# Kernel optimization log

Hardware: AMD Instinct MI355X
Metric: run time of the kernel (lower is better)

The kernel has to match this reference:

```python
import math
import jax, jax.numpy as jnp
from jax import lax
import numpy as np

D_MODEL = 2048
BATCH = 4
SEQ = 2048
DEPTH = 2

MIX_W = 1024
CONV_W = 3
CONV_CH = MIX_W
S5_CH = MIX_W
S5_GROUP = 16
S5_GROUPS = S5_CH // S5_GROUP
S5_STATE = 64
SB_HEADS = 8
SB_BLOCK = 128
GLA_HEADS = 4
GLA_DK = MIX_W // 2 // GLA_HEADS
GLA_DV = MIX_W // GLA_HEADS
GLA_RANK = 16
GLA_TAU = 16.0
GLA_CHUNK = 16
D_FF = ((-(-8 * D_MODEL // 3)) + 255) // 256 * 256
DEEPNORM_ALPHA = (2.0 * DEPTH) ** 0.25
DEEPNORM_BETA = (8.0 * DEPTH) ** -0.25
IN_SPLITS = (CONV_CH, CONV_CH, CONV_CH,
             S5_CH,
             MIX_W, MIX_W, MIX_W,
             GLA_HEADS * GLA_DK, GLA_HEADS * GLA_DK,
             GLA_HEADS * GLA_DV, GLA_HEADS * GLA_DV,
             GLA_RANK,
             D_MODEL, D_MODEL, D_MODEL, D_MODEL)
IN_WIDTH = sum(IN_SPLITS)


def _layer_norm(x, eps=1e-5):
    x32 = x.astype(jnp.float32)
    mu = jnp.mean(x32, axis=-1, keepdims=True)
    var = jnp.mean(jnp.square(x32 - mu), axis=-1, keepdims=True)
    return ((x32 - mu) * lax.rsqrt(var + eps)).astype(x.dtype)


def _short_conv(b_gate, c_gate, x_in, conv_w):
    h = c_gate * x_in
    y = lax.conv_general_dilated(h, conv_w[:, None, :].astype(h.dtype), (1,), [(CONV_W - 1, 0)],
                                 dimension_numbers=('NWC', 'WIO', 'NWC'),
                                 feature_group_count=h.shape[-1])
    return b_gate * y


def _s5(u, lam_re, lam_im, b_re, b_im, c_re, c_im, d_skip, log_dt):
    f32 = jnp.float32
    bsz, seq, _ = u.shape
    u32 = u.astype(f32)
    ug = u32.reshape(bsz, seq, S5_GROUPS, S5_GROUP)
    lr, li = lam_re.astype(f32), lam_im.astype(f32)
    dt = jnp.exp(log_dt.astype(f32))[:, None]
    mag = jnp.exp(lr * dt)
    ang = li * dt
    ab_re, ab_im = mag * jnp.cos(ang), mag * jnp.sin(ang)
    den = lr * lr + li * li
    nr, ni = ab_re - 1.0, ab_im
    f_re = (nr * lr + ni * li) / den
    f_im = (ni * lr - nr * li) / den
    br, bi = b_re.astype(f32), b_im.astype(f32)
    bb_re = f_re[..., None] * br - f_im[..., None] * bi
    bb_im = f_re[..., None] * bi + f_im[..., None] * br
    xr = jnp.einsum('blgh,gph->blgp', ug, bb_re)
    xi = jnp.einsum('blgh,gph->blgp', ug, bb_im)
    a_re = jnp.broadcast_to(ab_re, xr.shape)
    a_im = jnp.broadcast_to(ab_im, xr.shape)

    def combine(e1, e2):
        a1r, a1i, b1r, b1i = e1
        a2r, a2i, b2r, b2i = e2
        return (a1r * a2r - a1i * a2i,
                a1r * a2i + a1i * a2r,
                a2r * b1r - a2i * b1i + b2r,
                a2r * b1i + a2i * b1r + b2i)

    _, _, sr, si = lax.associative_scan(combine, (a_re, a_im, xr, xi), axis=1)
    y = (jnp.einsum('blgp,ghp->blgh', sr, c_re.astype(f32))
         - jnp.einsum('blgp,ghp->blgh', si, c_im.astype(f32)))
    y = y.reshape(bsz, seq, S5_CH) + d_skip.astype(f32) * u32
    return y.astype(u.dtype)


def _stick_breaking(q, k, v):
    bsz, seq, nh, dh = q.shape
    q = q * dh ** -0.5
    outs = []
    for i in range(seq // SB_BLOCK):
        t0 = i * SB_BLOCK
        kv_len = t0 + SB_BLOCK
        q_blk = q[:, t0:kv_len]
        k_blk, v_blk = k[:, :kv_len], v[:, :kv_len]
        z = jnp.einsum('bthd,bshd->bhts', q_blk, k_blk).astype(jnp.float32)
        t_pos = t0 + jnp.arange(SB_BLOCK)[:, None]
        s_pos = jnp.arange(kv_len)[None, :]
        mask = s_pos < t_pos
        log_beta = jax.nn.log_sigmoid(z)
        log_1m = jnp.where(mask, jax.nn.log_sigmoid(-z), 0.0)
        tail = lax.cumsum(log_1m, axis=3, reverse=True) - log_1m
        w = jnp.where(mask, jnp.exp(log_beta + tail), 0.0)
        outs.append(jnp.einsum('bhts,bshd->bthd', w.astype(v.dtype), v_blk))
    return jnp.concatenate(outs, axis=1)


def _gla_chunked(q, k, v, log_a):
    f32 = jnp.float32
    bsz, seq, nh, dk = q.shape
    dv = v.shape[-1]
    n = seq // GLA_CHUNK

    def chunks(t):
        return t.astype(f32).reshape(bsz, n, GLA_CHUNK, nh, t.shape[-1]).transpose(0, 3, 1, 2, 4)

    qc = chunks(q) * dk ** -0.5
    kc, vc, la = chunks(k), chunks(v), chunks(log_a)
    b = jnp.cumsum(la, axis=3)
    causal = jnp.tril(jnp.ones((GLA_CHUNK, GLA_CHUNK), bool))
    diff = b[:, :, :, :, None, :] - b[:, :, :, None, :, :]
    decay = jnp.exp(jnp.where(causal[:, :, None], diff, -jnp.inf))
    scores = jnp.einsum('bhntk,bhnsk,bhntsk->bhnts', qc, kc, decay)
    o_intra = jnp.einsum('bhnts,bhnsv->bhntv', scores, vc)
    b_end = b[:, :, :, -1:, :]
    q_dec = qc * jnp.exp(b)
    k_dec = kc * jnp.exp(b_end - b)
    a_end = jnp.exp(b_end[:, :, :, 0, :])

    def step(state, inp):
        q_n, k_n, v_n, a_n = inp
        o_n = jnp.einsum('bhtk,bhkv->bhtv', q_n, state)
        state = a_n[..., None] * state + jnp.einsum('bhsk,bhsv->bhkv', k_n, v_n)
        return state, o_n

    xs = (jnp.moveaxis(q_dec, 2, 0), jnp.moveaxis(k_dec, 2, 0),
          jnp.moveaxis(vc, 2, 0), jnp.moveaxis(a_end, 2, 0))
    s0 = jnp.zeros((bsz, nh, dk, dv), f32)
    _, o_inter = lax.scan(step, s0, xs)
    o = o_intra + jnp.moveaxis(o_inter, 0, 2)
    return o.transpose(0, 2, 3, 1, 4).reshape(bsz, seq, nh, dv).astype(q.dtype)


def _hybrid_mixer(h, w_in, conv_w, w_conv_out, lam_re, lam_im, b_re, b_im, c_re, c_im, d_skip,
                  log_dt, w_s5_val, w_s5_gate, w_sb_out, gla_w_gate, gla_b_gate, gla_norm_g,
                  w_gla_out, w_o):
    bsz, seq, _ = h.shape
    proj = h @ w_in
    split_at = np.cumsum(IN_SPLITS)[:-1].tolist()
    (cv_b, cv_c, cv_x, s5_u, sb_q, sb_k, sb_v, gl_q, gl_k, gl_v, gl_r, gl_lr,
     g_conv, g_s5, g_sb, g_gla) = jnp.split(proj, split_at, axis=-1)

    def heads(t, nh):
        return t.reshape(bsz, seq, nh, -1)

    y_conv = _short_conv(cv_b, cv_c, cv_x, conv_w) @ w_conv_out
    s = jax.nn.gelu(_s5(s5_u, lam_re, lam_im, b_re, b_im, c_re, c_im, d_skip, log_dt))
    y_s5 = (s @ w_s5_val) * jax.nn.sigmoid(s @ w_s5_gate)
    o_sb = _stick_breaking(heads(sb_q, SB_HEADS), heads(sb_k, SB_HEADS), heads(sb_v, SB_HEADS))
    y_sb = o_sb.reshape(bsz, seq, MIX_W) @ w_sb_out
    log_a = jax.nn.log_sigmoid((gl_lr @ gla_w_gate + gla_b_gate).astype(jnp.float32)) / GLA_TAU
    o_gla = _gla_chunked(heads(gl_q, GLA_HEADS), heads(gl_k, GLA_HEADS), heads(gl_v, GLA_HEADS),
                         log_a.reshape(bsz, seq, GLA_HEADS, GLA_DK))
    o_gla = _layer_norm(o_gla) * gla_norm_g.reshape(GLA_HEADS, GLA_DV)
    y_gla = (o_gla.reshape(bsz, seq, MIX_W) * jax.nn.silu(gl_r)) @ w_gla_out
    merged = (jax.nn.sigmoid(g_conv) * y_conv + jax.nn.sigmoid(g_s5) * y_s5
              + jax.nn.sigmoid(g_sb) * y_sb + jax.nn.sigmoid(g_gla) * y_gla)
    return merged @ w_o


def setup_inputs(seed: int = 0) -> dict:
    key = jax.random.key(seed)
    ks = jax.random.split(key, 32)
    f32 = jnp.float32

    def nrm(i, shape, scale):
        return jax.random.normal(ks[i], shape, f32) * scale

    L, D = DEPTH, D_MODEL
    G, P, H = S5_GROUPS, S5_STATE, S5_GROUP
    return {
        'x': nrm(0, (BATCH, SEQ, D), 1.0),
        'c': nrm(1, (BATCH, D), 1.0),
        'ada_w': nrm(2, (L, D, 6 * D), 0.5 * D ** -0.5),
        'ada_b': nrm(3, (L, 6 * D), 0.02),
        'w_in': nrm(4, (L, D, IN_WIDTH), D ** -0.5),
        'conv_w': nrm(5, (L, CONV_W, CONV_CH), CONV_W ** -0.5),
        'w_conv_out': nrm(6, (L, CONV_CH, D), CONV_CH ** -0.5),
        's5_lam_re': -0.5 + nrm(7, (L, G, P), 0.01),
        's5_lam_im': jnp.pi * jnp.arange(P, dtype=f32) + nrm(8, (L, G, P), 0.01),
        's5_b_re': nrm(9, (L, G, P, H), (2 * H) ** -0.5),
        's5_b_im': nrm(10, (L, G, P, H), (2 * H) ** -0.5),
        's5_c_re': nrm(11, (L, G, H, P), P ** -0.5),
        's5_c_im': nrm(12, (L, G, H, P), P ** -0.5),
        's5_d': nrm(13, (L, S5_CH), 1.0),
        's5_log_dt': jax.random.uniform(ks[14], (L, G), f32, math.log(1e-3), math.log(1e-1)),
        'w_s5_val': nrm(15, (L, S5_CH, D), S5_CH ** -0.5),
        'w_s5_gate': nrm(16, (L, S5_CH, D), S5_CH ** -0.5),
        'w_sb_out': nrm(17, (L, MIX_W, D), MIX_W ** -0.5),
        'gla_w_gate': nrm(18, (L, GLA_RANK, GLA_HEADS * GLA_DK), GLA_RANK ** -0.5),
        'gla_b_gate': nrm(19, (L, GLA_HEADS * GLA_DK), 0.1),
        'gla_norm_g': 1.0 + nrm(20, (L, GLA_HEADS * GLA_DV), 0.02),
        'w_gla_out': nrm(21, (L, MIX_W, D), MIX_W ** -0.5),
        'w_o': nrm(22, (L, D, D), DEEPNORM_BETA * D ** -0.5),
        'ln1_g': 1.0 + nrm(23, (L, D), 0.02),
        'ln1_b': nrm(24, (L, D), 0.02),
        'ffn_w_gate': nrm(25, (L, D, D_FF), D ** -0.5),
        'ffn_w_up': nrm(26, (L, D, D_FF), D ** -0.5),
        'ffn_w_down': nrm(27, (L, D_FF, D), DEEPNORM_BETA * D_FF ** -0.5),
        'ln2_g': 1.0 + nrm(28, (L, D), 0.02),
        'ln2_b': nrm(29, (L, D), 0.02),
    }


def reference(x, c, ada_w, ada_b, w_in, conv_w, w_conv_out, s5_lam_re, s5_lam_im, s5_b_re, s5_b_im,
              s5_c_re, s5_c_im, s5_d, s5_log_dt, w_s5_val, w_s5_gate, w_sb_out, gla_w_gate,
              gla_b_gate, gla_norm_g, w_gla_out, w_o, ln1_g, ln1_b, ffn_w_gate, ffn_w_up,
              ffn_w_down, ln2_g, ln2_b):
    for l in range(DEPTH):
        mod = jax.nn.silu(c) @ ada_w[l] + ada_b[l]
        sh1, sc1, gt1, sh2, sc2, gt2 = [m[:, None, :] for m in jnp.split(mod, 6, axis=-1)]
        h = _layer_norm(x) * (1.0 + sc1) + sh1
        mix = _hybrid_mixer(h, w_in[l], conv_w[l], w_conv_out[l], s5_lam_re[l], s5_lam_im[l],
                            s5_b_re[l], s5_b_im[l], s5_c_re[l], s5_c_im[l], s5_d[l], s5_log_dt[l],
                            w_s5_val[l], w_s5_gate[l], w_sb_out[l], gla_w_gate[l], gla_b_gate[l],
                            gla_norm_g[l], w_gla_out[l], w_o[l])
        x = _layer_norm(DEEPNORM_ALPHA * x + gt1 * mix) * ln1_g[l] + ln1_b[l]
        h = _layer_norm(x) * (1.0 + sc2) + sh2
        ff = (jax.nn.silu(h @ ffn_w_gate[l]) * (h @ ffn_w_up[l])) @ ffn_w_down[l]
        x = _layer_norm(DEEPNORM_ALPHA * x + gt2 * ff) * ln2_g[l] + ln2_b[l]
    return x
```

## Files before the change

kernel.hip:

```cpp
#include <hip/hip_runtime.h>
#include <hip/hip_cooperative_groups.h>
#include <cstdio>
#include <cstdint>
namespace cg = cooperative_groups;

#define LAS __attribute__((address_space(3)))
typedef unsigned short bf16_t;
typedef short bf16x8 __attribute__((ext_vector_type(8)));
typedef short s16x4 __attribute__((ext_vector_type(4)));
typedef float f32x4 __attribute__((ext_vector_type(4)));
typedef unsigned u32x4 __attribute__((ext_vector_type(4)));
typedef unsigned u32x2 __attribute__((ext_vector_type(2)));

constexpr int DM = 2048, NB = 4, SEQ = 2048, MTOK = NB * SEQ, NPROJ = 18432, NIN = 18448, DFF = 5632, NGU = 2 * DFF;
constexpr int C_CVB = 0, C_CVC = 1024, C_CVX = 2048, C_S5U = 3072, C_SBQ = 4096, C_SBK = 5120, C_SBV = 6144, C_GLQ = 7168,
              C_GLK = 7680, C_GLV = 8192, C_GLR = 9216, C_GCONV = 10240, C_GS5 = 12288, C_GSB = 14336, C_GGLA = 16384;
constexpr int BR_CONV = 0, BR_S5 = 1024, BR_SB = 2048, BR_GLA = 3072, NBR = 4096;
constexpr float ALPHA = 1.41421356237f;
constexpr float QSCALE = 0.08838834764831845f;

constexpr size_t MiB = 1u << 20;
constexpr size_t W_LAYER = 167 * MiB;
constexpr size_t WO_WIN = 0, WO_WBR = 73 * MiB, WO_WO = 93 * MiB, WO_WGU = 101 * MiB, WO_WD = 145 * MiB;
constexpr size_t WS_W = 0;
// ... 296 lines not shown
        const int nl = (lane & 15) * 4;
        if (r < C0) { const int kb = r / 289, nb = r % 289, j = nb * 64 + nl;
            const float* base = a.in[I_WIN] + (size_t)l * DM * NIN;
            const float* sp = j < 10240 ? base + j : (j < 18432 ? base + j + 16 : (j < 18448 ? base + (j - 8192) : nullptr));
            tr_item(sp, NIN, kb * 64, (bf16_t*)(wl + WO_WIN), DM, nb * 64, scr, lane); continue; }
        r -= C0;
        if (r < C1) { const int kb = r / 160, nb = r % 160, j = nb * 64 + nl; const float* sp;
            if (j < 2048) sp = a.in[I_WCO] + (size_t)l * 1024 * DM + j;
            else if (j < 4096) sp = a.in[I_WSB] + (size_t)l * 1024 * DM + (j - 2048);
            else if (j < 6144) sp = a.in[I_WGLA] + (size_t)l * 1024 * DM + (j - 4096);
            else { const int rr = j - 6144, tile = rr >> 8, w = rr & 255; sp = (w < 128 ? a.in[I_WS5V] : a.in[I_WS5G]) + (size_t)l * 1024 * DM + tile * 128 + (w & 127); }
            tr_item(sp, DM, kb * 64, (bf16_t*)(wl + WO_WBR), 1024, nb * 64, scr, lane); continue; }
        r -= C1;
        if (r < C2) { const int kb = r / 32, nb = r % 32, j = nb * 64 + nl;
            tr_item(a.in[I_WO] + (size_t)l * DM * DM + j, DM, kb * 64, (bf16_t*)(wl + WO_WO), DM, nb * 64, scr, lane); continue; }
        r -= C2;
        if (r < C3) { const int kb = r / 176, nb = r % 176, j = nb * 64 + nl; const int tile = j >> 8, w = j & 255;
            const float* sp = (w < 128 ? a.in[I_FFG] : a.in[I_FFU]) + (size_t)l * DM * DFF + tile * 128 + (w & 127);
            tr_item(sp, DFF, kb * 64, (bf16_t*)(wl + WO_WGU), DM, nb * 64, scr, lane); continue; }
        r -= C3;
        { const int kb = r / 32, nb = r % 32, j = nb * 64 + nl;
            tr_item(a.in[I_FFD] + (size_t)l * DFF * DM + j, DM, kb * 64, (bf16_t*)(wl + WO_WD), DFF, nb * 64, scr, lane); }
    }
}

__device__ __forceinline__ void p0_adaln_item(const Args& a, unsigned char* smem, int item, int tid) {
    const int lane = tid & 63, w = tid >> 6;
    float* sc = (float*)smem;
    float* red = (float*)(smem + 32768);
    const int l = item / 192, col0 = (item % 192) * 64;
    const float* wp = a.in[I_ADAW] + (size_t)l * DM * 12288 + col0 + lane;
    float acc0 = 0.f, acc1 = 0.f, acc2 = 0.f, acc3 = 0.f;
    const int k0 = w * 256;
#pragma unroll 8
    for (int k = k0; k < k0 + 256; ++k) { const float wv = wp[(size_t)k * 12288];
        acc0 += sc[k] * wv; acc1 += sc[2048 + k] * wv; acc2 += sc[4096 + k] * wv; acc3 += sc[6144 + k] * wv; }
    red[(w * 4 + 0) * 64 + lane] = acc0; red[(w * 4 + 1) * 64 + lane] = acc1; red[(w * 4 + 2) * 64 + lane] = acc2; red[(w * 4 + 3) * 64 + lane] = acc3;
    __syncthreads();
    if (tid < 256) { const int b = tid >> 6, col = tid & 63; float s = a.in[I_ADAB][l * 12288 + col0 + col];
#pragma unroll
        for (int ww = 0; ww < 8; ++ww) s += red[(ww * 4 + b) * 64 + col];
        ((float*)(a.ws + WS_MOD))[(size_t)(l * 4 + b) * 12288 + col0 + col] = s; }
    __syncthreads();
}

__device__ __forceinline__ void p0_s5pre_item(const Args& a, unsigned char* smem, int item, int tid) {
    const int l = item >> 6, g = item & 63, lg = l * 64 + g;
    float2* Bb = (float2*)(smem + 40960);
    float2* Cc = Bb + 1024;
    float2* Pw = Cc + 1024;
    float* Kt = (float*)(Pw + 17 * 64);
    float2* Ff = (float2*)(Kt + 4096);
    unsigned char* s5w = a.ws + WS_S5M + (size_t)l * S5_LAYER;
    if (tid < 64) { const int p = tid;
        const double dt = exp((double)a.in[I_LOGDT][lg]);
        const double lr = (double)a.in[I_LRE][lg * 64 + p], li = (double)a.in[I_LIM][lg * 64 + p];
        const double rev = li * dt * 0.15915494309189535;
        double abr = 0.0, abi = 0.0;
        for (int tau = 0; tau <= 16; ++tau) { const double mg = exp(lr * dt * tau); double x = rev * tau; x -= rint(x);
            const double s = sinpi(2.0 * x), c = cospi(2.0 * x);
            Pw[tau * 64 + p] = make_float2((float)(mg * c), (float)(mg * s));
            if (tau == 1) { abr = mg * c; abi = mg * s; } }
        const double den = lr * lr + li * li, nr = abr - 1.0, ni = abi;
        Ff[p] = make_float2((float)((nr * lr + ni * li) / den), (float)((ni * lr - nr * li) / den));
        ((float2*)(s5w + S5O_A16))[g * 64 + p] = Pw[16 * 64 + p];
    }
    __syncthreads();
// ... 24 lines not shown
            *(unsigned*)(MI + (size_t)n2 * 256 + k2) = pk2(v[0], v[1]); }
    }
    __syncthreads();
}

__device__ __forceinline__ void ln_stats(const f32x4 (&v)[8], float& mean, float& rstd) {
    float s = 0.f;
#pragma unroll
    for (int j = 0; j < 8; ++j) s += (v[j][0] + v[j][1]) + (v[j][2] + v[j][3]);
    mean = wave_sum(s) * (1.f / DM); float q = 0.f;
#pragma unroll
    for (int j = 0; j < 8; ++j) { const f32x4 d = v[j] - mean; q += (d[0] * d[0] + d[1] * d[1]) + (d[2] * d[2] + d[3] * d[3]); }
    rstd = rsqrtf(wave_sum(q) * (1.f / DM) + 1e-5f);
}
__device__ __forceinline__ void ln_mod_store(const f32x4 (&v)[8], const float* sc, const float* sh, bf16_t* hrow, int lane) {
    float mean, rstd; ln_stats(v, mean, rstd);
#pragma unroll
    for (int j = 0; j < 8; ++j) { const int c = 4 * lane + 256 * j; const f32x4 s = *(const f32x4*)(sc + c), t = *(const f32x4*)(sh + c);
        const f32x4 y = (v[j] - mean) * rstd * (s + 1.f) + t; u32x2 w; w.x = pk2(y[0], y[1]); w.y = pk2(y[2], y[3]); *(u32x2*)(hrow + c) = w; }
}
__device__ __forceinline__ void ln_phase(const float* in, const float* g, const float* bta, float* xo, const float* modsc, const float* modsh, bf16_t* H, int gw, int ngw, int lane) {
    for (int m = gw; m < MTOK; m += ngw) {
        f32x4 v[8];
#pragma unroll
        for (int j = 0; j < 8; ++j) v[j] = *(const f32x4*)(in + (size_t)m * DM + 4 * lane + 256 * j);
        if (g) { float mean, rstd; ln_stats(v, mean, rstd);
#pragma unroll
            for (int j = 0; j < 8; ++j) { const int c = 4 * lane + 256 * j; const f32x4 gg = *(const f32x4*)(g + c), bb = *(const f32x4*)(bta + c);
                v[j] = (v[j] - mean) * rstd * gg + bb; *(f32x4*)(xo + (size_t)m * DM + c) = v[j]; } }
        if (modsc) { const int b = m >> 11; ln_mod_store(v, modsc + (size_t)b * 12288, modsh + (size_t)b * 12288, H + (size_t)m * DM, lane); }
    }
}

__device__ __forceinline__ void conv_item(const bf16_t* P, bf16_t* BR, const float* cw, int it, int tid) {
    const int idx = it * 512 + tid, m = idx >> 7, c8 = (idx & 127) * 8, t = m & (SEQ - 1);
    const bf16_t* pr = P + (size_t)m * NPROJ;
    float accv[8];
#pragma unroll
    for (int i = 0; i < 8; ++i) accv[i] = 0.f;
#pragma unroll
    for (int j = 0; j < 3; ++j) { const int dtk = 2 - j; if (t - dtk < 0) continue;
        const bf16_t* pj = pr - (size_t)dtk * NPROJ;
        const u32x4 cc = *(const u32x4*)(pj + C_CVC + c8), xx = *(const u32x4*)(pj + C_CVX + c8);
        const f32x4 w0 = *(const f32x4*)(cw + j * 1024 + c8), w1 = *(const f32x4*)(cw + j * 1024 + c8 + 4);
        accv[0] += w0[0] * lo16(cc.x) * lo16(xx.x); accv[1] += w0[1] * hi16(cc.x) * hi16(xx.x);
        accv[2] += w0[2] * lo16(cc.y) * lo16(xx.y); accv[3] += w0[3] * hi16(cc.y) * hi16(xx.y);
        accv[4] += w1[0] * lo16(cc.z) * lo16(xx.z); accv[5] += w1[1] * hi16(cc.z) * hi16(xx.z);
        accv[6] += w1[2] * lo16(cc.w) * lo16(xx.w); accv[7] += w1[3] * hi16(cc.w) * hi16(xx.w); }
    const u32x4 bb = *(const u32x4*)(pr + C_CVB + c8);
    u32x4 o; o.x = pk2(accv[0] * lo16(bb.x), accv[1] * hi16(bb.x)); o.y = pk2(accv[2] * lo16(bb.y), accv[3] * hi16(bb.y));
    o.z = pk2(accv[4] * lo16(bb.z), accv[5] * hi16(bb.z)); o.w = pk2(accv[6] * lo16(bb.w), accv[7] * hi16(bb.w));
    *(u32x4*)(BR + (size_t)m * NBR + BR_CONV + c8) = o;
}

__device__ __forceinline__ void lr_item(const bf16_t* Hh, const bf16_t* Wlr, float* LR, int it, int lane) {
    const int c16 = lane & 15, q = lane >> 4;
    const bf16_t* ap = Hh + (size_t)(16 * it + c16) * DM + 8 * q; const bf16_t* bp = Wlr + (size_t)c16 * DM + 8 * q;
    f32x4 acc = {0.f, 0.f, 0.f, 0.f};
#pragma unroll 1
    for (int k0 = 0; k0 < 64; k0 += 8) { bf16x8 af[8], bfr[8];
#pragma unroll
        for (int u = 0; u < 8; ++u) { af[u] = *(const bf16x8*)(ap + 32 * (k0 + u)); bfr[u] = *(const bf16x8*)(bp + 32 * (k0 + u)); }
#pragma unroll
        for (int u = 0; u < 8; ++u) acc = MFMA16(af[u], bfr[u], acc); }
#pragma unroll
    for (int j = 0; j < 4; ++j) LR[(size_t)(16 * it + 4 * q + j) * 16 + c16] = acc[j];
}

__device__ __forceinline__ void s5a_item(const bf16_t* P, const bf16_t* MIN, float* SLOC, int wi, int lane) {
    const int g = wi >> 5, ct = wi & 31, c16 = lane & 15, q = lane >> 4;
    const int cc = ct * 16 + c16, b = cc >> 7, c = cc & 127;
    bf16x8 bf[8];
#pragma unroll
    for (int ks = 0; ks < 8; ++ks) bf[ks] = *(const bf16x8*)(P + (size_t)(b * SEQ + c * 16 + 2 * ks + (q >> 1)) * NPROJ + C_S5U + g * 16 + (q & 1) * 8);
    const bf16_t* Mg = MIN + (size_t)g * 128 * 256;
    float* out = SLOC + ((size_t)(b * 128 + c) * 64 + g) * 128;
#pragma unroll
    for (int rt = 0; rt < 8; ++rt) { f32x4 acc = {0.f, 0.f, 0.f, 0.f};
#pragma unroll
        for (int ks = 0; ks < 8; ++ks) { const bf16x8 af = *(const bf16x8*)(Mg + (size_t)(16 * rt + c16) * 256 + 32 * ks + 8 * q); acc = MFMA16(af, bf[ks], acc); }
        *(f32x4*)(out + 16 * rt + 4 * q) = acc; }
}

__device__ __forceinline__ void s5c_item(const bf16_t* P, const bf16_t* MROW, const bf16_t* SPREV, const float* dsk, bf16_t* BR, int wi, int lane) {
    const int g = wi >> 5, ct = wi & 31, c16 = lane & 15, q = lane >> 4;
    const int cc = ct * 16 + c16, b = cc >> 7, c = cc & 127;
    bf16x8 bf[12];
#pragma unroll
    for (int ks = 0; ks < 8; ++ks) bf[ks] = *(const bf16x8*)(P + (size_t)(b * SEQ + c * 16 + 2 * ks + (q >> 1)) * NPROJ + C_S5U + g * 16 + (q & 1) * 8);
    const bf16_t* sp = SPREV + ((size_t)(b * 128 + c) * 64 + g) * 128;
#pragma unroll
    for (int ks = 0; ks < 4; ++ks) bf[8 + ks] = *(const bf16x8*)(sp + 32 * ks + 8 * q);
    const bf16_t* Mg = MROW + (size_t)g * 256 * 384;
    const f32x4 dv = *(const f32x4*)(dsk + g * 16 + 4 * q);
#pragma unroll
    for (int i = 0; i < 16; ++i) { f32x4 acc = {0.f, 0.f, 0.f, 0.f};
        const bf16_t* mrow = Mg + (size_t)(16 * i + c16) * 384 + 8 * q;
#pragma unroll
        for (int ks = 0; ks < 8; ++ks) if (ks <= (i >> 1)) { const bf16x8 af = *(const bf16x8*)(mrow + 32 * ks); acc = MFMA16(af, bf[ks], acc); }
#pragma unroll
        for (int ks = 8; ks < 12; ++ks) { const bf16x8 af = *(const bf16x8*)(mrow + 32 * ks); acc = MFMA16(af, bf[ks], acc); }
        const size_t m = (size_t)b * SEQ + c * 16 + i;
        const u32x2 uw = *(const u32x2*)(P + m * NPROJ + C_S5U + g * 16 + 4 * q);
        const float y0 = acc[0] + dv[0] * lo16(uw.x), y1 = acc[1] + dv[1] * hi16(uw.x), y2 = acc[2] + dv[2] * lo16(uw.y), y3 = acc[3] + dv[3] * hi16(uw.y);
        u32x2 o; o.x = pk2(gelu_tanh(y0), gelu_tanh(y1)); o.y = pk2(gelu_tanh(y2), gelu_tanh(y3));
        *(u32x2*)(BR + m * NBR + BR_S5 + g * 16 + 4 * q) = o; }
}

__device__ __forceinline__ void stage_vt64(const bf16_t* P, size_t m0, int vcol0, bf16_t* VT, int tid) {
#pragma unroll
    for (int i = 0; i < 4; ++i) { const int id = tid + 512 * i, t = id >> 5, v8 = (id & 31) * 8;
        const u32x4 vv = *(const u32x4*)(P + (m0 + t) * NPROJ + vcol0 + v8);
        VT[(v8 + 0) * 72 + t] = (bf16_t)(vv.x & 0xffffu); VT[(v8 + 1) * 72 + t] = (bf16_t)(vv.x >> 16);
        VT[(v8 + 2) * 72 + t] = (bf16_t)(vv.y & 0xffffu); VT[(v8 + 3) * 72 + t] = (bf16_t)(vv.y >> 16);
        VT[(v8 + 4) * 72 + t] = (bf16_t)(vv.z & 0xffffu); VT[(v8 + 5) * 72 + t] = (bf16_t)(vv.z >> 16);
        VT[(v8 + 6) * 72 + t] = (bf16_t)(vv.w & 0xffffu); VT[(v8 + 7) * 72 + t] = (bf16_t)(vv.w >> 16); }
}
// ... 19 lines not shown
#pragma unroll
        for (int r = 0; r < 16; ++r) z += lr[r] * wg[r];
        const float la = (fminf(z, 0.f) - __logf(1.f + __expf(-fabsf(z)))) * (1.f / 16.f);
        run += la; bl[tt] = run; }
    part[tg * 128 + k] = run;
    __syncthreads();
    float off = 0.f, bend = 0.f;
#pragma unroll
    for (int g2 = 0; g2 < 4; ++g2) { const float pv = part[g2 * 128 + k]; bend += pv; if (g2 < tg) off += pv; }
    if (tg == 0) AEND[(size_t)(bh * 32 + cn) * 128 + k] = __expf(bend);
    unsigned kd[8];
#pragma unroll
    for (int tt = 0; tt < 16; tt += 2) {
        const float b0 = bl[tt] + off, b1 = bl[tt + 1] + off; const size_t t0 = m0 + 16 * tg + tt;
        BCUM[t0 * 512 + h * 128 + k] = b0; BCUM[(t0 + 1) * 512 + h * 128 + k] = b1;
        const float k0v = bf2f(P[t0 * NPROJ + C_GLK + h * 128 + k]), k1v = bf2f(P[(t0 + 1) * NPROJ + C_GLK + h * 128 + k]);
        kd[tt >> 1] = pk2(k0v * __expf(bend - b0), k1v * __expf(bend - b1)); }
    { u32x4 w0, w1; w0.x = kd[0]; w0.y = kd[1]; w0.z = kd[2]; w0.w = kd[3]; w1.x = kd[4]; w1.y = kd[5]; w1.z = kd[6]; w1.w = kd[7];
      *(u32x4*)(KdT + k * 72 + 16 * tg) = w0; *(u32x4*)(KdT + k * 72 + 16 * tg + 8) = w1; }
    __syncthreads();
    float* out = LCT + (size_t)(bh * 32 + cn) * 32768;
#pragma unroll
    for (int vi = 0; vi < 2; ++vi) { const int vt = 2 * w + vi;
        const bf16x8 a0 = *(const bf16x8*)(VT + (16 * vt + c16) * 72 + 8 * q), a1 = *(const bf16x8*)(VT + (16 * vt + c16) * 72 + 32 + 8 * q);
#pragma unroll
        for (int kt = 0; kt < 8; ++kt) { f32x4 acc = {0.f, 0.f, 0.f, 0.f};
            const bf16x8 b0 = *(const bf16x8*)(KdT + (16 * kt + c16) * 72 + 8 * q), b1 = *(const bf16x8*)(KdT + (16 * kt + c16) * 72 + 32 + 8 * q);
            acc = MFMA16(a0, b0, acc); acc = MFMA16(a1, b1, acc);
#pragma unroll
            for (int j = 0; j < 4; ++j) out[(size_t)(16 * vt + 4 * q + j) * 128 + 16 * kt + c16] = acc[j]; } }
    __syncthreads();
}

__device__ __forceinline__ void glac_item(const bf16_t* P, const float* BCUM, const bf16_t* SNT, const float* gn, bf16_t* BR, unsigned char* smem, int it, int tid) {
    const int bh = it >> 5, cn = it & 31, b = bh >> 2, h = bh & 3; const size_t m0 = (size_t)b * SEQ + cn * 64;
    const int lane = tid & 63, w = tid >> 6, c16 = lane & 15, q = lane >> 4;
    bf16_t* Qd = (bf16_t*)smem;
    bf16_t* Ki = (bf16_t*)(smem + 17408);
    bf16_t* Pm = (bf16_t*)(smem + 34816);
    bf16_t* VT = (bf16_t*)(smem + 44032);
    float* st = (float*)(smem + 44032 + 36864);
    stage_vt64(P, m0, C_GLV + h * 256, VT, tid);
    { const int k = tid & 127, tg = tid >> 7;
#pragma unroll 4
      for (int tt = 0; tt < 16; ++tt) { const int t = 16 * tg + tt; const size_t m = m0 + t;
          const float bv = BCUM[m * 512 + h * 128 + k];
          const float qv = bf2f(P[m * NPROJ + C_GLQ + h * 128 + k]), kv = bf2f(P[m * NPROJ + C_GLK + h * 128 + k]);
          Qd[t * 136 + k] = (bf16_t)f2bf(qv * QSCALE * __expf(bv)); Ki[t * 136 + k] = (bf16_t)f2bf(kv * __expf(-bv)); } }
    __syncthreads();
#pragma unroll
    for (int ti = 0; ti < 2; ++ti) { const int tile = 2 * w + ti, tt = tile >> 2, stl = tile & 3; f32x4 acc = {0.f, 0.f, 0.f, 0.f};
        if (stl <= tt) {
#pragma unroll
            for (int ks = 0; ks < 4; ++ks) { const bf16x8 af = *(const bf16x8*)(Qd + (16 * tt + c16) * 136 + 32 * ks + 8 * q), bfr = *(const bf16x8*)(Ki + (16 * stl + c16) * 136 + 32 * ks + 8 * q);
                acc = MFMA16(af, bfr, acc); } }
#pragma unroll
        for (int j = 0; j < 4; ++j) { const int t = 16 * tt + 4 * q + j, s = 16 * stl + c16; Pm[t * 72 + s] = (bf16_t)f2bf((s <= t) ? acc[j] : 0.f); } }
    __syncthreads();
    {
        const int tt = w & 3, vt0 = 8 * (w >> 2);
        bf16x8 pa[2], qa[4];
#pragma unroll
        for (int ks = 0; ks < 2; ++ks) pa[ks] = *(const bf16x8*)(Pm + (16 * tt + c16) * 72 + 32 * ks + 8 * q);
#pragma unroll
        for (int ks = 0; ks < 4; ++ks) qa[ks] = *(const bf16x8*)(Qd + (16 * tt + c16) * 136 + 32 * ks + 8 * q);
        const bf16_t* Sg = SNT + (size_t)(bh * 32 + cn) * 32768;
        f32x4 o[8];
#pragma unroll
        for (int vi = 0; vi < 8; ++vi) { const int vt = vt0 + vi; f32x4 acc = {0.f, 0.f, 0.f, 0.f};
#pragma unroll
            for (int ks = 0; ks < 2; ++ks) { const bf16x8 bfr = *(const bf16x8*)(VT + (16 * vt + c16) * 72 + 32 * ks + 8 * q); acc = MFMA16(pa[ks], bfr, acc); }
#pragma unroll
            for (int ks = 0; ks < 4; ++ks) { const bf16x8 bfr = *(const bf16x8*)(Sg + (size_t)(16 * vt + c16) * 128 + 32 * ks + 8 * q); acc = MFMA16(qa[ks], bfr, acc); }
            o[vi] = acc; }
        float s1[4], s2[4];
#pragma unroll
        for (int j = 0; j < 4; ++j) { float a1 = 0.f, a2 = 0.f;
#pragma unroll
            for (int vi = 0; vi < 8; ++vi) { a1 += o[vi][j]; a2 += o[vi][j] * o[vi][j]; }
#pragma unroll
            for (int x = 1; x < 16; x <<= 1) { a1 += __shfl_xor(a1, x); a2 += __shfl_xor(a2, x); }
            s1[j] = a1; s2[j] = a2; }
        if (c16 == 0) {
#pragma unroll
            for (int j = 0; j < 4; ++j) { st[((w >> 2) * 64 + 16 * tt + 4 * q + j) * 2] = s1[j]; st[((w >> 2) * 64 + 16 * tt + 4 * q + j) * 2 + 1] = s2[j]; } }
        __syncthreads();
#pragma unroll
        for (int j = 0; j < 4; ++j) { const int t = 16 * tt + 4 * q + j;
            const float a1 = st[t * 2] + st[(64 + t) * 2], a2 = st[t * 2 + 1] + st[(64 + t) * 2 + 1];
            const float mean = a1 * (1.f / 256.f), var = a2 * (1.f / 256.f) - mean * mean, rstd = rsqrtf(var + 1e-5f);
            const size_t m = m0 + t;
#pragma unroll
            for (int vi = 0; vi < 8; ++vi) { const int v = 16 * (vt0 + vi) + c16;
                const float r = bf2f(P[m * NPROJ + C_GLR + h * 256 + v]);
                BR[m * NBR + BR_GLA + h * 256 + v] = (bf16_t)f2bf((o[vi][j] - mean) * rstd * gn[h * 256 + v] * siluf_(r)); } }
    }
    __syncthreads();
}

template <bool MASKED>
__device__ __forceinline__ void sb_weights(const f32x4 (&s)[4], int key0, int tq, int q, float& R, bf16x8& wA, bf16x8& wB) {
    constexpr float SC2 = QSCALE * 1.4426950408889634f;
    float z[4][4], c[4][4];
#pragma unroll
    for (int sb = 0; sb < 4; ++sb)
#pragma unroll
        for (int j = 0; j < 4; ++j) { z[sb][j] = s[sb][j] * SC2; const float sp = __builtin_amdgcn_logf(1.f + __builtin_amdgcn_exp2f(z[sb][j]));
            c[sb][j] = (!MASKED || (key0 + 16 * sb + 4 * q + j) < tq) ? sp : 0.f; }
    float aft[4], all[4];
#pragma unroll
    for (int sb = 0; sb < 4; ++sb) { c[sb][2] += c[sb][3]; c[sb][1] += c[sb][2]; c[sb][0] += c[sb][1];
        const float T = c[sb][0], ax = __shfl_xor(T, 16), bx = T + ax, cx = __shfl_xor(bx, 32);
        aft[sb] = ((q & 1) ? 0.f : ax) + ((q & 2) ? 0.f : cx); all[sb] = bx + cx; }
    float base[4];
    base[3] = R + aft[3]; base[2] = R + all[3] + aft[2]; base[1] = R + all[3] + all[2] + aft[1]; base[0] = R + all[3] + all[2] + all[1] + aft[0];
    R += (all[0] + all[1]) + (all[2] + all[3]);
    float wv[4][4];
#pragma unroll
    for (int sb = 0; sb < 4; ++sb)
#pragma unroll
        for (int j = 0; j < 4; ++j) { const float e = __builtin_amdgcn_exp2f(z[sb][j] - (c[sb][j] + base[sb]));
            wv[sb][j] = (!MASKED || (key0 + 16 * sb + 4 * q + j) < tq) ? e : 0.f; }
    union { bf16x8 v; unsigned u[4]; } a, b;
    a.u[0] = pk2(wv[0][0], wv[0][1]); a.u[1] = pk2(wv[0][2], wv[0][3]); a.u[2] = pk2(wv[1][0], wv[1][1]); a.u[3] = pk2(wv[1][2], wv[1][3]);
    b.u[0] = pk2(wv[2][0], wv[2][1]); b.u[1] = pk2(wv[2][2], wv[2][3]); b.u[2] = pk2(wv[3][0], wv[3][1]); b.u[3] = pk2(wv[3][2], wv[3][3]);
    wA = a.v; wB = b.v;
}

__device__ __forceinline__ void attn_unit(const bf16_t* P, bf16_t* BR, unsigned char* smem, int unit, int tid) {
// ... 141 lines not shown
    XcdBarrier xbar = xcd_barrier_post((unsigned*)(ws + WS_CTL), xst);
#define IN(k) (lo <= (k) && (k) < hi)
#ifndef DUP_BR
#define DUP_BR 0
#endif
#ifndef DUP_PROJ
#define DUP_PROJ 0
#endif
#ifndef DUP_GU
#define DUP_GU 0
#endif
#ifndef DUP_WO
#define DUP_WO 0
#endif
#ifndef DUP_DOWN
#define DUP_DOWN 0
#endif
#ifndef REPMASK
#define REPMASK 0u
#endif
#define REPS(kind) ((((unsigned)(REPMASK) >> (kind)) & 1u) ? 2 : 1)
#define PHASE(k, kind) if (IN(k)) for (int rep_ = 0; rep_ < REPS(kind); ++rep_, (rep_ < REPS(kind) ? (xcd_barrier(xbar), 0) : 0))
#define SEAM(k) do { if (IN(k) && IN((k) + 1)) { if ((k) == 0) grid.sync(); else xcd_barrier(xbar); } FRESH(); } while (0)
#define FRESH() do { tid = threadIdx.x; asm volatile("" : "+v"(tid)); lane = tid & 63; wave = __builtin_amdgcn_readfirstlane(tid >> 6); bid = blockIdx.x; asm volatile("" : "+s"(bid)); G = gridDim.x; asm volatile("" : "+s"(G)); gw = bid * 8 + wave; ngw = G * 8; } while (0)

    PHASE(0, 0) {
        {
            float* sc = (float*)smem;
            for (int i = tid; i < NB * DM; i += 512) sc[i] = siluf_(a.in[I_C][i]);
            __syncthreads();
            for (int it = bid; it < 384; it += G) p0_adaln_item(a, smem, it, tid);
            __syncthreads();
        }
        for (int it = bid; it < 128; it += G) p0_s5pre_item(a, smem, it, tid);
        __syncthreads();
        p0_transposes(a, smem, gw, ngw, wave, lane);
        __syncthreads();
    }
    SEAM(0);

    for (int l = 0; l < 2; ++l) {
        const int pb = 1 + 11 * l;
        const unsigned char* wl = ws + WS_W + (size_t)l * W_LAYER;
        const unsigned char* s5w = ws + WS_S5M + (size_t)l * S5_LAYER;
        const float* modl = MOD + (size_t)l * 4 * 12288;
        const float* xin = l == 0 ? a.in[I_X] : a.out;
        PHASE(pb + 0, 1) if (l == 0) ln_phase(xin, nullptr, nullptr, nullptr, modl + 2048, modl, H, gw, ngw, lane);
        if (l == 0) SEAM(pb + 0);
        PHASE(pb + 1, 2) { pg8::Gemm g{H, (const bf16_t*)(wl + WO_WIN), DM, DM, DM}; pg8::StaticOrder S; S.init(MTOK, NPROJ, G, bid); S.dup = DUP_PROJ;
            pg8::EpiBf16 E{PROJ, NPROJ}; pg8::gemm_phase(lds, g, S, E, tid);
            if (wave < 2 && bid + G * wave < 512) lr_item(H, (const bf16_t*)(wl + WO_WIN) + (size_t)18432 * DM, LRB, bid + G * wave, lane); }
        SEAM(pb + 1);
        PHASE(pb + 2, 3) {
#ifndef REP_ATTN
#define REP_ATTN 1
#endif
#ifndef REP_GLAA
#define REP_GLAA 1
#endif
            for (int rr = 0; rr < REP_ATTN; ++rr) for (int u = bid; u < 256; u += G) attn_unit(PROJ, BR, smem, u, tid);
            for (int rr = 0; rr < REP_GLAA; ++rr) for (int it = bid; it < 512; it += G) glaa_item(PROJ, LRB, a.in[I_GLAWG] + (size_t)l * 16 * 512, a.in[I_GLABG] + l * 512, BCUM, AEND, LCT, smem, it, tid);
            for (int it = gw; it < 2048; it += ngw) s5a_item(PROJ, (const bf16_t*)(s5w + S5O_MIN), SLOC, it, lane);
            for (int it = bid; it < 2048; it += G) conv_item(PROJ, BR, a.in[I_CONVW] + (size_t)l * 3 * 1024, it, tid);
        }
        SEAM(pb + 2);
        PHASE(pb + 3, 4) {
            for (int it = bid; it < 32 + 1024; it += G) {
                if (it < 32) { const int idx = it * 512 + tid, b = idx >> 12, g = (idx >> 6) & 63, p = idx & 63;
                    const float2 ab = ((const float2*)(s5w + S5O_A16))[g * 64 + p]; float sr = 0.f, si = 0.f;
#pragma unroll 4
                    for (int c = 0; c < 128; ++c) { const size_t base = ((size_t)(b * 128 + c) * 64 + g) * 128;
                        SPREV[base + p] = (bf16_t)f2bf(sr); SPREV[base + 64 + p] = (bf16_t)f2bf(si);
                        const float lr = SLOC[base + p], li = SLOC[base + 64 + p];
                        const float nr = ab.x * sr - ab.y * si + lr, ni = ab.x * si + ab.y * sr + li; sr = nr; si = ni; } }
                else { const int idx = (it - 32) * 512 + tid, bh = idx >> 15, e = idx & 32767, k = e & 127; float s = 0.f;
#pragma unroll 4
                    for (int cn = 0; cn < 32; ++cn) { const size_t base = (size_t)(bh * 32 + cn);
                        SNT[base * 32768 + e] = (bf16_t)f2bf(s);
                        s = AEND[base * 128 + k] * s + LCT[base * 32768 + e]; } }
            }
        }
        SEAM(pb + 3);
        PHASE(pb + 4, 5) {
            for (int it = bid; it < 512; it += G) glac_item(PROJ, BCUM, SNT, a.in[I_GLANG] + l * 1024, BR, smem, it, tid);
            for (int it = gw; it < 2048; it += ngw) s5c_item(PROJ, (const bf16_t*)(s5w + S5O_MROW), SPREV, a.in[I_S5D] + l * 1024, BR, it, lane);
        }
        SEAM(pb + 4);
        PHASE(pb + 5, 6) { pg8::Gemm g{BR, (const bf16_t*)(wl + WO_WBR), NBR, 1024, 1024}; pg8::BranchOrder S{G, bid, DUP_BR};
            pg8::EpiBranch E{PROJ, Y, MBF}; pg8::gemm_phase(lds, g, S, E, tid); }
        SEAM(pb + 5);
        PHASE(pb + 6, 7) { pg8::Gemm g{MBF, (const bf16_t*)(wl + WO_WO), DM, DM, DM}; pg8::StaticOrder S; S.init(MTOK, DM, G, bid); S.dup = DUP_WO;
            pg8::EpiResid E{xin, modl + 2 * 2048, Y}; pg8::gemm_phase(lds, g, S, E, tid); }
        SEAM(pb + 6);
        PHASE(pb + 7, 8) ln_phase(Y, a.in[I_LN1G] + l * DM, a.in[I_LN1B] + l * DM, X1, modl + 4 * 2048, modl + 3 * 2048, H, gw, ngw, lane);
        SEAM(pb + 7);
        PHASE(pb + 8, 9) { pg8::Gemm g{H, (const bf16_t*)(wl + WO_WGU), DM, DM, DM}; pg8::StaticOrder S; S.init(MTOK, NGU, G, bid); S.dup = DUP_GU;
            pg8::EpiGateUp E{ACT}; pg8::gemm_phase(lds, g, S, E, tid); }
        SEAM(pb + 8);
        PHASE(pb + 9, 10) { pg8::Gemm g{ACT, (const bf16_t*)(wl + WO_WD), DFF, DFF, DFF}; pg8::StaticOrder S; S.init(MTOK, DM, G, bid); S.dup = DUP_DOWN;
            pg8::EpiResid E{X1, modl + 5 * 2048, Y}; pg8::gemm_phase(lds, g, S, E, tid); }
        SEAM(pb + 9);
        PHASE(pb + 10, 11) { const float* modn = MOD + (size_t)(l + 1) * 4 * 12288;
            ln_phase(Y, a.in[I_LN2G] + l * DM, a.in[I_LN2B] + l * DM, a.out, l == 0 ? modn + 2048 : nullptr, l == 0 ? modn : nullptr, H, gw, ngw, lane); }
        if (l == 0) SEAM(pb + 10);
    }
#undef IN
#undef SEAM
}

#ifndef MK_SPLIT
#define MK_SPLIT 0
#endif
extern "C" void kernel_launch(void* const* d_in, const int* in_sizes, int n_in, void* d_out, int out_size, void* d_ws, size_t ws_size, hipStream_t stream) {
    static int grid = 0;
    if (grid == 0) {
        if (n_in != 30 || ws_size < WS_END) { fprintf(stderr, "kernel_launch: unexpected n_in %d or ws_size %zu (< %zu)\n", n_in, ws_size, (size_t)WS_END); grid = -1; return; }
        int dev = 0, cus = 0, per_cu = 0;
        hipGetDevice(&dev); hipDeviceGetAttribute(&cus, hipDeviceAttributeMultiprocessorCount, dev);
// ... 20 lines not shown
```

Measured before the change: 4.018 ms.

## Vectorize GLA staging and output, batch scan loads, add restrict qualifiers

The GLA chunk kernel now stages Q/K with 16-byte vector loads and stores. Its output normalisation writes to an LDS tile first, then applies the gain and SiLU gate with coalesced vector accesses. The S5 and GLA inter-chunk scans prefetch a block of chunk inputs into registers before the serial recurrence, taking the load latency off the dependency chain. Smaller tweaks add __restrict__ to several item functions, raise the unroll factor in the adaLN matvec, rotate the S5 precompute item start across blocks, and add REP_ macros for repeat-timing experiments. The main risks are higher register pressure from the unrolled prefetch arrays and additional LDS use.

```diff
diff --git a/kernel.hip b/kernel.hip
--- a/kernel.hip
+++ b/kernel.hip
@@ -352,7 +352,7 @@
     const float* wp = a.in[I_ADAW] + (size_t)l * DM * 12288 + col0 + lane;
     float acc0 = 0.f, acc1 = 0.f, acc2 = 0.f, acc3 = 0.f;
     const int k0 = w * 256;
-#pragma unroll 8
+#pragma unroll 32
     for (int k = k0; k < k0 + 256; ++k) { const float wv = wp[(size_t)k * 12288];
         acc0 += sc[k] * wv; acc1 += sc[2048 + k] * wv; acc2 += sc[4096 + k] * wv; acc3 += sc[6144 + k] * wv; }
     red[(w * 4 + 0) * 64 + lane] = acc0; red[(w * 4 + 1) * 64 + lane] = acc1; red[(w * 4 + 2) * 64 + lane] = acc2; red[(w * 4 + 3) * 64 + lane] = acc3;
@@ -443,7 +443,7 @@
     }
 }
 
-__device__ __forceinline__ void conv_item(const bf16_t* P, bf16_t* BR, const float* cw, int it, int tid) {
+__device__ __forceinline__ void conv_item(const bf16_t* __restrict__ P, bf16_t* __restrict__ BR, const float* __restrict__ cw, int it, int tid) {
     const int idx = it * 512 + tid, m = idx >> 7, c8 = (idx & 127) * 8, t = m & (SEQ - 1);
     const bf16_t* pr = P + (size_t)m * NPROJ;
     float accv[8];
@@ -478,7 +478,7 @@
     for (int j = 0; j < 4; ++j) LR[(size_t)(16 * it + 4 * q + j) * 16 + c16] = acc[j];
 }
 
-__device__ __forceinline__ void s5a_item(const bf16_t* P, const bf16_t* MIN, float* SLOC, int wi, int lane) {
+__device__ __forceinline__ void s5a_item(const bf16_t* __restrict__ P, const bf16_t* __restrict__ MIN, float* __restrict__ SLOC, int wi, int lane) {
     const int g = wi >> 5, ct = wi & 31, c16 = lane & 15, q = lane >> 4;
     const int cc = ct * 16 + c16, b = cc >> 7, c = cc & 127;
     bf16x8 bf[8];
@@ -493,7 +493,7 @@
         *(f32x4*)(out + 16 * rt + 4 * q) = acc; }
 }
 
-__device__ __forceinline__ void s5c_item(const bf16_t* P, const bf16_t* MROW, const bf16_t* SPREV, const float* dsk, bf16_t* BR, int wi, int lane) {
+__device__ __forceinline__ void s5c_item(const bf16_t* __restrict__ P, const bf16_t* __restrict__ MROW, const bf16_t* __restrict__ SPREV, const float* __restrict__ dsk, bf16_t* __restrict__ BR, int wi, int lane) {
     const int g = wi >> 5, ct = wi & 31, c16 = lane & 15, q = lane >> 4;
     const int cc = ct * 16 + c16, b = cc >> 7, c = cc & 127;
     bf16x8 bf[12];
@@ -579,7 +579,8 @@
     __syncthreads();
 }
 
-__device__ __forceinline__ void glac_item(const bf16_t* P, const float* BCUM, const bf16_t* SNT, const float* gn, bf16_t* BR, unsigned char* smem, int it, int tid) {
+__device__ __forceinline__ void glac_item(const bf16_t* __restrict__ P, const float* __restrict__ BCUM, const bf16_t* __restrict__ SNT, const float* __restrict__ gn,
+                                          bf16_t* __restrict__ BR, unsigned char* smem, int it, int tid) {
     const int bh = it >> 5, cn = it & 31, b = bh >> 2, h = bh & 3; const size_t m0 = (size_t)b * SEQ + cn * 64;
     const int lane = tid & 63, w = tid >> 6, c16 = lane & 15, q = lane >> 4;
     bf16_t* Qd = (bf16_t*)smem;
@@ -587,13 +588,22 @@
     bf16_t* Pm = (bf16_t*)(smem + 34816);
     bf16_t* VT = (bf16_t*)(smem + 44032);
     float* st = (float*)(smem + 44032 + 36864);
+    bf16_t* On = (bf16_t*)(smem + 81920);
     stage_vt64(P, m0, C_GLV + h * 256, VT, tid);
-    { const int k = tid & 127, tg = tid >> 7;
-#pragma unroll 4
-      for (int tt = 0; tt < 16; ++tt) { const int t = 16 * tg + tt; const size_t m = m0 + t;
-          const float bv = BCUM[m * 512 + h * 128 + k];
-          const float qv = bf2f(P[m * NPROJ + C_GLQ + h * 128 + k]), kv = bf2f(P[m * NPROJ + C_GLK + h * 128 + k]);
-          Qd[t * 136 + k] = (bf16_t)f2bf(qv * QSCALE * __expf(bv)); Ki[t * 136 + k] = (bf16_t)f2bf(kv * __expf(-bv)); } }
+#pragma unroll
+    for (int i = 0; i < 2; ++i) { const int id = tid + 512 * i, t = id >> 4, k8 = (id & 15) * 8; const size_t m = m0 + t;
+        const f32x4 b0 = *(const f32x4*)(BCUM + m * 512 + h * 128 + k8), b1 = *(const f32x4*)(BCUM + m * 512 + h * 128 + k8 + 4);
+        const u32x4 qv = *(const u32x4*)(P + m * NPROJ + C_GLQ + h * 128 + k8), kv = *(const u32x4*)(P + m * NPROJ + C_GLK + h * 128 + k8);
+        float e[8], qf[8], kf[8];
+        e[0] = b0[0]; e[1] = b0[1]; e[2] = b0[2]; e[3] = b0[3]; e[4] = b1[0]; e[5] = b1[1]; e[6] = b1[2]; e[7] = b1[3];
+        qf[0] = lo16(qv.x); qf[1] = hi16(qv.x); qf[2] = lo16(qv.y); qf[3] = hi16(qv.y); qf[4] = lo16(qv.z); qf[5] = hi16(qv.z); qf[6] = lo16(qv.w); qf[7] = hi16(qv.w);
+        kf[0] = lo16(kv.x); kf[1] = hi16(kv.x); kf[2] = lo16(kv.y); kf[3] = hi16(kv.y); kf[4] = lo16(kv.z); kf[5] = hi16(kv.z); kf[6] = lo16(kv.w); kf[7] = hi16(kv.w);
+        u32x4 qo, ko;
+        qo.x = pk2(qf[0] * QSCALE * __expf(e[0]), qf[1] * QSCALE * __expf(e[1])); qo.y = pk2(qf[2] * QSCALE * __expf(e[2]), qf[3] * QSCALE * __expf(e[3]));
+        qo.z = pk2(qf[4] * QSCALE * __expf(e[4]), qf[5] * QSCALE * __expf(e[5])); qo.w = pk2(qf[6] * QSCALE * __expf(e[6]), qf[7] * QSCALE * __expf(e[7]));
+        ko.x = pk2(kf[0] * __expf(-e[0]), kf[1] * __expf(-e[1])); ko.y = pk2(kf[2] * __expf(-e[2]), kf[3] * __expf(-e[3]));
+        ko.z = pk2(kf[4] * __expf(-e[4]), kf[5] * __expf(-e[5])); ko.w = pk2(kf[6] * __expf(-e[6]), kf[7] * __expf(-e[7]));
+        *(u32x4*)(Qd + t * 136 + k8) = qo; *(u32x4*)(Ki + t * 136 + k8) = ko; }
     __syncthreads();
 #pragma unroll
     for (int ti = 0; ti < 2; ++ti) { const int tile = 2 * w + ti, tt = tile >> 2, stl = tile & 3; f32x4 acc = {0.f, 0.f, 0.f, 0.f};
@@ -636,12 +646,20 @@
         for (int j = 0; j < 4; ++j) { const int t = 16 * tt + 4 * q + j;
             const float a1 = st[t * 2] + st[(64 + t) * 2], a2 = st[t * 2 + 1] + st[(64 + t) * 2 + 1];
             const float mean = a1 * (1.f / 256.f), var = a2 * (1.f / 256.f) - mean * mean, rstd = rsqrtf(var + 1e-5f);
-            const size_t m = m0 + t;
-#pragma unroll
-            for (int vi = 0; vi < 8; ++vi) { const int v = 16 * (vt0 + vi) + c16;
-                const float r = bf2f(P[m * NPROJ + C_GLR + h * 256 + v]);
-                BR[m * NBR + BR_GLA + h * 256 + v] = (bf16_t)f2bf((o[vi][j] - mean) * rstd * gn[h * 256 + v] * siluf_(r)); } }
-    }
+#pragma unroll
+            for (int vi = 0; vi < 8; ++vi) On[t * 264 + 16 * (vt0 + vi) + c16] = (bf16_t)f2bf((o[vi][j] - mean) * rstd); }
+    }
+    __syncthreads();
+#pragma unroll
+    for (int i = 0; i < 4; ++i) { const int id = tid + 512 * i, t = id >> 5, v8 = (id & 31) * 8; const size_t m = m0 + t;
+        const u32x4 ov = *(const u32x4*)(On + t * 264 + v8); const u32x4 rv = *(const u32x4*)(P + m * NPROJ + C_GLR + h * 256 + v8);
+        const f32x4 g0 = *(const f32x4*)(gn + h * 256 + v8), g1 = *(const f32x4*)(gn + h * 256 + v8 + 4);
+        u32x4 w4;
+        w4.x = pk2(lo16(ov.x) * g0[0] * siluf_(lo16(rv.x)), hi16(ov.x) * g0[1] * siluf_(hi16(rv.x)));
+        w4.y = pk2(lo16(ov.y) * g0[2] * siluf_(lo16(rv.y)), hi16(ov.y) * g0[3] * siluf_(hi16(rv.y)));
+        w4.z = pk2(lo16(ov.z) * g1[0] * siluf_(lo16(rv.z)), hi16(ov.z) * g1[1] * siluf_(hi16(rv.z)));
+        w4.w = pk2(lo16(ov.w) * g1[2] * siluf_(lo16(rv.w)), hi16(ov.w) * g1[3] * siluf_(hi16(rv.w)));
+        *(u32x4*)(BR + m * NBR + BR_GLA + h * 256 + v8) = w4; }
     __syncthreads();
 }
 
@@ -849,7 +867,7 @@
             for (int it = bid; it < 384; it += G) p0_adaln_item(a, smem, it, tid);
             __syncthreads();
         }
-        for (int it = bid; it < 128; it += G) p0_s5pre_item(a, smem, it, tid);
+        for (int it = (bid + 128) % G; it < 128; it += G) p0_s5pre_item(a, smem, it, tid);
         __syncthreads();
         p0_transposes(a, smem, gw, ngw, wave, lane);
         __syncthreads();
@@ -885,22 +903,33 @@
             for (int it = bid; it < 32 + 1024; it += G) {
                 if (it < 32) { const int idx = it * 512 + tid, b = idx >> 12, g = (idx >> 6) & 63, p = idx & 63;
                     const float2 ab = ((const float2*)(s5w + S5O_A16))[g * 64 + p]; float sr = 0.f, si = 0.f;
-#pragma unroll 4
-                    for (int c = 0; c < 128; ++c) { const size_t base = ((size_t)(b * 128 + c) * 64 + g) * 128;
-                        SPREV[base + p] = (bf16_t)f2bf(sr); SPREV[base + 64 + p] = (bf16_t)f2bf(si);
-                        const float lr = SLOC[base + p], li = SLOC[base + 64 + p];
-                        const float nr = ab.x * sr - ab.y * si + lr, ni = ab.x * si + ab.y * sr + li; sr = nr; si = ni; } }
+#pragma unroll 1
+                    for (int c0 = 0; c0 < 128; c0 += 16) { float lr[16], li[16];
+#pragma unroll
+                        for (int u = 0; u < 16; ++u) { const size_t base = ((size_t)(b * 128 + c0 + u) * 64 + g) * 128; lr[u] = SLOC[base + p]; li[u] = SLOC[base + 64 + p]; }
+#pragma unroll
+                        for (int u = 0; u < 16; ++u) { const size_t base = ((size_t)(b * 128 + c0 + u) * 64 + g) * 128;
+                            SPREV[base + p] = (bf16_t)f2bf(sr); SPREV[base + 64 + p] = (bf16_t)f2bf(si);
+                            const float nr = ab.x * sr - ab.y * si + lr[u], ni = ab.x * si + ab.y * sr + li[u]; sr = nr; si = ni; } } }
                 else { const int idx = (it - 32) * 512 + tid, bh = idx >> 15, e = idx & 32767, k = e & 127; float s = 0.f;
-#pragma unroll 4
+                    float av[32], lv[32];
+#pragma unroll
+                    for (int cn = 0; cn < 32; ++cn) { const size_t base = (size_t)(bh * 32 + cn); av[cn] = AEND[base * 128 + k]; lv[cn] = LCT[base * 32768 + e]; }
+#pragma unroll
                     for (int cn = 0; cn < 32; ++cn) { const size_t base = (size_t)(bh * 32 + cn);
-                        SNT[base * 32768 + e] = (bf16_t)f2bf(s);
-                        s = AEND[base * 128 + k] * s + LCT[base * 32768 + e]; } }
+                        SNT[base * 32768 + e] = (bf16_t)f2bf(s); s = av[cn] * s + lv[cn]; } }
             }
         }
         SEAM(pb + 3);
         PHASE(pb + 4, 5) {
-            for (int it = bid; it < 512; it += G) glac_item(PROJ, BCUM, SNT, a.in[I_GLANG] + l * 1024, BR, smem, it, tid);
-            for (int it = gw; it < 2048; it += ngw) s5c_item(PROJ, (const bf16_t*)(s5w + S5O_MROW), SPREV, a.in[I_S5D] + l * 1024, BR, it, lane);
+#ifndef REP_GLAC
+#define REP_GLAC 1
+#endif
+#ifndef REP_S5C
+#define REP_S5C 1
+#endif
+            for (int rr = 0; rr < REP_GLAC; ++rr) for (int it = bid; it < 512; it += G) glac_item(PROJ, BCUM, SNT, a.in[I_GLANG] + l * 1024, BR, smem, it, tid);
+            for (int rr = 0; rr < REP_S5C; ++rr) for (int it = gw; it < 2048; it += ngw) s5c_item(PROJ, (const bf16_t*)(s5w + S5O_MROW), SPREV, a.in[I_S5D] + l * 1024, BR, it, lane);
         }
         SEAM(pb + 4);
         PHASE(pb + 5, 6) { pg8::Gemm g{BR, (const bf16_t*)(wl + WO_WBR), NBR, 1024, 1024}; pg8::BranchOrder S{G, bid, DUP_BR};
```

New measurement: 3.840 ms. 1.05x faster.
